# Kernel tuning notes

Measured on AMD Instinct MI355X. Metric: run time of the kernel, lower is better.

Reference implementation:

```python
import math
import jax
import jax.numpy as jnp
from jax import lax
import numpy as np


D_MODEL = 1024
BATCH = 2
SEQ = 16384
DEPTH = 2
DEC_BATCH = 16
DEC_SEQ = 2048

PLE_DIM = 256
D_FF = 2816
ROPE_THETA = 10000.0
NORM_EPS = 1e-6
Q_BLOCK = 128
N_BRANCH = 4
BRANCH_WIDTH = 256
NEG_BIG = -1e30

MLA_HEADS = 4
MLA_Q_RANK = 256
MLA_KV_RANK = 128
MLA_NOPE = 64
MLA_ROPE = 32
MLA_V = 64

DIFF_HEADS = 4
DIFF_HD = 32
DIFF_VD = 2 * DIFF_HD
DIFF_QK = 2 * DIFF_HEADS * DIFF_HD
DIFF_V_COLS = DIFF_HEADS * DIFF_VD

DN_HEADS = 4
DN_DK = 64
DN_DV = 64
DN_CONV = 5
DN_CHUNK = 64
DN_QKV = DN_HEADS * (2 * DN_DK + DN_DV)

DIL_GROUPS = ((128, 1), (512, 4), (2048, 16))
DIL_HEADS = 4
DIL_HD = 64
DIL_COLS = len(DIL_GROUPS) * DIL_HEADS * DIL_HD

IN_SIZES = (MLA_Q_RANK, MLA_KV_RANK, MLA_ROPE,
            DIFF_QK, DIFF_QK, DIFF_V_COLS,
            DN_QKV, DN_HEADS, DN_HEADS, DN_HEADS, DN_HEADS, DN_HEADS * DN_DV,
            DIL_COLS, DIL_COLS, DIL_COLS)
IN_COLS = sum(IN_SIZES)


def rmsnorm(x, g):
    xf = x.astype(jnp.float32)
    y = xf * lax.rsqrt(jnp.mean(xf * xf, axis=-1, keepdims=True) + NORM_EPS)
    return (y * g.astype(jnp.float32)).astype(x.dtype)


def l2norm(x):
    return x * lax.rsqrt(jnp.sum(x * x, axis=-1, keepdims=True) + NORM_EPS)


def swiglu(x, w1, w3, w2):
    return (jax.nn.silu(x @ w1) * (x @ w3)) @ w2


def rope(x):
    S, d = x.shape[1], x.shape[-1]
    inv = ROPE_THETA ** (-jnp.arange(0, d, 2, dtype=jnp.float32) / d)
    ang = jnp.arange(S, dtype=jnp.float32)[:, None] * inv[None, :]
    cos = jnp.cos(ang)[None, :, None, :]
    sin = jnp.sin(ang)[None, :, None, :]
    xf = x.astype(jnp.float32)
    x1, x2 = xf[..., : d // 2], xf[..., d // 2:]
    return jnp.concatenate([x1 * cos - x2 * sin, x2 * cos + x1 * sin], axis=-1).astype(x.dtype)


def split_cols(t, sizes):
    offs = np.cumsum(sizes)[:-1].tolist()
    return jnp.split(t, offs, axis=-1)


def softmax_attention(q, k, v, scale):
    B, S, H, dk = q.shape
    nb = S // Q_BLOCK
    qb = jnp.moveaxis(q.reshape(B, nb, Q_BLOCK, H, dk), 1, 0)

    def block(qi):
        s = jnp.einsum('bqhd,bkhd->bhqk', qi, k, preferred_element_type=jnp.float32) * scale
        p = jax.nn.softmax(s, axis=-1).astype(v.dtype)
        return jnp.einsum('bhqk,bkhe->bqhe', p, v)

    o = lax.map(block, qb)
    return jnp.moveaxis(o, 0, 1).reshape(B, S, H, v.shape[-1])


def mla_mixer(c_q, c_kv, k_r, q_norm, kv_norm, w_uq, w_ukv):
    B, S, _ = c_q.shape
    q = (rmsnorm(c_q, q_norm) @ w_uq).reshape(B, S, MLA_HEADS, MLA_NOPE + MLA_ROPE)
    q = jnp.concatenate([q[..., :MLA_NOPE], rope(q[..., MLA_NOPE:])], axis=-1)
    kv = (rmsnorm(c_kv, kv_norm) @ w_ukv).reshape(B, S, MLA_HEADS, MLA_NOPE + MLA_V)
    k_nope, v = kv[..., :MLA_NOPE], kv[..., MLA_NOPE:]
    k_rope = rope(k_r[:, :, None, :])
    k = jnp.concatenate([k_nope, jnp.broadcast_to(k_rope, (B, S, MLA_HEADS, MLA_ROPE))], axis=-1)
    o = softmax_attention(q, k, v, (MLA_NOPE + MLA_ROPE) ** -0.5)
    return o.reshape(B, S, MLA_HEADS * MLA_V)


def diff_mixer(q, k, v, lam, subln, lambda_init):
    B, S, _ = q.shape
    H, d = DIFF_HEADS, DIFF_HD
    q = rope(q.reshape(B, S, 2 * H, d)).reshape(B, S, H, 2, d)
    k = rope(k.reshape(B, S, 2 * H, d)).reshape(B, S, H, 2, d)
    v = v.reshape(B, S, H, DIFF_VD)
    lf = lam.astype(jnp.float32)
    lambda_full = jnp.exp(jnp.sum(lf[0] * lf[1])) - jnp.exp(jnp.sum(lf[2] * lf[3])) + lambda_init
    nb = S // Q_BLOCK
    qb = jnp.moveaxis(q.reshape(B, nb, Q_BLOCK, H, 2, d), 1, 0)

    def block(qi):
        s = jnp.einsum('bqhmd,bkhmd->bhmqk', qi, k, preferred_element_type=jnp.float32) * d ** -0.5
        p = jax.nn.softmax(s, axis=-1)
        a = (p[:, :, 0] - lambda_full * p[:, :, 1]).astype(v.dtype)
        return jnp.einsum('bhqk,bkhe->bqhe', a, v)

    o = jnp.moveaxis(lax.map(block, qb), 0, 1).reshape(B, S, H, DIFF_VD)
    o = rmsnorm(o, subln) * (1.0 - lambda_init)
    return o.reshape(B, S, H * DIFF_VD)


def short_conv(x, w):
    K, C = w.shape
    pad = (K - 1) // 2
    return lax.conv_general_dilated(x, w[:, None, :].astype(x.dtype), window_strides=(1,),
                                    padding=[(pad, pad)], dimension_numbers=('NWC', 'WIO', 'NWC'),
                                    feature_group_count=C)


def gated_delta_chunked(q, k, v, beta, g):
    B, S, H, dk = q.shape
    dv = v.shape[-1]
    C = DN_CHUNK
    N = S // C

    def chunks(t):
        return jnp.swapaxes(t.reshape((B, N, C) + t.shape[2:]), 2, 3)

    qc, kc, vc, bc = chunks(q), chunks(k), chunks(v), chunks(beta)
    gc = jnp.cumsum(chunks(g), axis=-1)
    idx = jnp.arange(C)
    incl = idx[:, None] >= idx[None, :]
    strict = idx[:, None] > idx[None, :]
    decay = jnp.exp(jnp.where(incl, gc[..., :, None] - gc[..., None, :], -jnp.inf))
    kb = kc * bc[..., None]
    a_mat = jnp.where(strict, jnp.einsum('bnhid,bnhjd->bnhij', kb, kc) * decay, 0.0)
    t_mat = a_mat + jnp.eye(C, dtype=a_mat.dtype)
    rhs = jnp.concatenate([vc * bc[..., None], kb * jnp.exp(gc)[..., None]], axis=-1)
    sol = lax.linalg.triangular_solve(t_mat, rhs, left_side=True, lower=True, unit_diagonal=True)
    u, w = sol[..., :dv], sol[..., dv:]
    intra = jnp.einsum('bnhid,bnhjd->bnhij', qc, kc) * decay
    q_dec = qc * jnp.exp(gc)[..., None]
    k_dec = kc * jnp.exp(gc[..., -1:] - gc)[..., None]
    g_last = jnp.exp(gc[..., -1])

    def step(state, xs):
        u_i, w_i, q_i, k_i, a_i, gl = xs
        v_new = u_i - jnp.einsum('bhcd,bhde->bhce', w_i, state)
        o_i = jnp.einsum('bhcd,bhde->bhce', q_i, state) + jnp.einsum('bhij,bhje->bhie', a_i, v_new)
        state = state * gl[..., None, None] + jnp.einsum('bhcd,bhce->bhde', k_i, v_new)
        return state, o_i

    xs = tuple(jnp.moveaxis(t, 1, 0) for t in (u, w, q_dec, k_dec, intra, g_last))
    state0 = jnp.zeros((B, H, dk, dv), jnp.float32)
    _, o = lax.scan(step, state0, xs)
    return jnp.transpose(o, (1, 0, 3, 2, 4)).reshape(B, S, H, dv)


def deltanet_mixer(qkv, a_f, b_f, a_b, b_b, z, conv_w, a_log, dt_bias, out_norm):
    B, S, _ = qkv.shape
    H = DN_HEADS
    act = jax.nn.silu(short_conv(qkv, conv_w))
    q, k, v = jnp.split(act, [H * DN_DK, 2 * H * DN_DK], axis=-1)
    q = l2norm(q.reshape(B, S, H, DN_DK).astype(jnp.float32)) * DN_DK ** -0.5
    k = l2norm(k.reshape(B, S, H, DN_DK).astype(jnp.float32))
    v = v.reshape(B, S, H, DN_DV).astype(jnp.float32)
    al = a_log.astype(jnp.float32)
    dtb = dt_bias.astype(jnp.float32)
    beta_f = jax.nn.sigmoid(b_f.astype(jnp.float32))
    g_f = -jnp.exp(al[0]) * jax.nn.softplus(a_f.astype(jnp.float32) + dtb[0])
    beta_b = jax.nn.sigmoid(b_b.astype(jnp.float32))
    g_b = -jnp.exp(al[1]) * jax.nn.softplus(a_b.astype(jnp.float32) + dtb[1])
    flip = lambda t: jnp.flip(t, axis=1)
    o_f = gated_delta_chunked(q, k, v, beta_f, g_f)
    o_b = flip(gated_delta_chunked(flip(q), flip(k), flip(v), flip(beta_b), flip(g_b)))
    o = rmsnorm(o_f + o_b, out_norm) * jax.nn.silu(z.reshape(B, S, H, DN_DV).astype(jnp.float32))
    return o.reshape(B, S, H * DN_DV).astype(qkv.dtype)


def dilated_window_attention(q, k, v, dilation, radius):
    B, S, H, d = q.shape
    L = S // dilation
    blk = radius
    nb = -(-L // blk)
    Lp = nb * blk
    Bp = B * dilation

    def by_residue(t):
        return jnp.transpose(t.reshape(B, L, dilation, H, d), (0, 2, 1, 3, 4)).reshape(Bp, L, H, d)

    qr = jnp.pad(by_residue(q), ((0, 0), (0, Lp - L), (0, 0), (0, 0))).reshape(Bp, nb, blk, H, d)

    def windows(t):
        tb = jnp.pad(by_residue(t), ((0, 0), (blk, Lp - L + blk), (0, 0), (0, 0))).reshape(Bp, nb + 2, blk, H, d)
        return jnp.concatenate([tb[:, :-2], tb[:, 1:-1], tb[:, 2:]], axis=2)

    kw, vw = windows(k), windows(v)
    s = jnp.einsum('bnqhd,bnkhd->bnhqk', qr, kw, preferred_element_type=jnp.float32) * d ** -0.5
    bi = jnp.arange(nb)[:, None, None] * blk
    t_idx = bi + jnp.arange(blk)[None, :, None]
    u_idx = bi - blk + jnp.arange(3 * blk)[None, None, :]
    valid = (jnp.abs(u_idx - t_idx) <= radius) & (u_idx >= 0) & (u_idx < L)
    s = jnp.where(valid[None, :, None], s, NEG_BIG)
    m = jnp.max(s, axis=-1, keepdims=True)
    e = jnp.exp(s - m)
    den = jnp.sum(e, axis=-1, keepdims=True)
    o = jnp.einsum('bnhqk,bnkhd->bnqhd', (e / den).astype(vw.dtype), vw)
    lse = (m + jnp.log(den))[..., 0]
    o = o.reshape(Bp, Lp, H, d)[:, :L]
    o = jnp.transpose(o.reshape(B, dilation, L, H, d), (0, 2, 1, 3, 4)).reshape(B, S, H, d)
    lse = jnp.transpose(lse, (0, 1, 3, 2)).reshape(Bp, Lp, H)[:, :L]
    lse = jnp.transpose(lse.reshape(B, dilation, L, H), (0, 2, 1, 3)).reshape(B, S, H)
    return o, lse


def dilated_mixer(q, k, v):
    B, S, _ = q.shape
    G = len(DIL_GROUPS)
    q = rope(q.reshape(B, S, G * DIL_HEADS, DIL_HD)).reshape(B, S, G, DIL_HEADS, DIL_HD)
    k = rope(k.reshape(B, S, G * DIL_HEADS, DIL_HD)).reshape(B, S, G, DIL_HEADS, DIL_HD)
    v = v.reshape(B, S, G, DIL_HEADS, DIL_HD)
    outs, lses = [], []
    for gi, (window, dilation) in enumerate(DIL_GROUPS):
        o_g, lse_g = dilated_window_attention(q[:, :, gi], k[:, :, gi], v[:, :, gi], dilation,
                                              window // (2 * dilation))
        outs.append(o_g.astype(jnp.float32))
        lses.append(lse_g)
    alpha = jax.nn.softmax(jnp.stack(lses, axis=0), axis=0)
    o = jnp.sum(alpha[..., None] * jnp.stack(outs, axis=0), axis=0)
    return o.reshape(B, S, DIL_HEADS * DIL_HD).astype(q.dtype)


def encoder_layer(x, p_l, w, li):
    x = x + 0.5 * swiglu(rmsnorm(x, w['norm_ff1']), w['ff1_w1'], w['ff1_w3'], w['ff1_w2'])
    h = rmsnorm(x, w['norm_mix'])
    (cq, ckv, kr, bq, bk, bv, cqkv, caf, cbf, cab, cbb, cz, dq, dk, dv) = split_cols(h @ w['w_in'], IN_SIZES)
# ... rest of the reference not shown
```

## Files before the change

kernel.hip:

```cpp
#include <hip/hip_runtime.h>
#include <hip/hip_cooperative_groups.h>
#include <stdint.h>
#include <stdio.h>
namespace cg = cooperative_groups;

typedef unsigned short bf16_t;
using bf16x8 = __attribute__((ext_vector_type(8))) short;
using bf16x4 = __attribute__((ext_vector_type(4))) short;
using f32x16 = __attribute__((ext_vector_type(16))) float;
using f32x4 = __attribute__((ext_vector_type(4))) float;
using u32x4 = __attribute__((ext_vector_type(4))) unsigned;
using u32x2 = __attribute__((ext_vector_type(2))) unsigned;

#define DI __device__ __forceinline__
#define MFMA32(a, b, c) __builtin_amdgcn_mfma_f32_32x32x16_bf16((a), (b), (c), 0, 0, 0)
#define MFMA16(a, b, c) __builtin_amdgcn_mfma_f32_16x16x32_bf16((a), (b), (c), 0, 0, 0)

constexpr int TG = 32768;
constexpr int NPR = 4608;
constexpr float EPS = 1e-6f;
constexpr float LOG2E = 1.4426950408889634f;
constexpr int C_CQ = 0, C_CKV = 256, C_BQ = 384, C_BK = 640, C_BV = 896, C_DNQKV = 1152, C_Z = 1920,
              C_DQ = 2176, C_DK = 2944, C_DV = 3712;
constexpr size_t MiB = 1048576;
constexpr size_t OFF_WB = 0, OFF_TAB = 57 * MiB, OFF_CNT = 63 * MiB, OFF_N = 64 * MiB, OFF_PR = 128 * MiB,
                 OFF_Q = 416 * MiB, OFF_K = 440 * MiB, OFF_V = 464 * MiB, OFF_AB = 480 * MiB, OFF_OD = 482 * MiB,
                 OFF_LSE = 530 * MiB, OFF_OF = 532 * MiB, OFF_OB = 548 * MiB, WS_NEED = 564 * MiB;
constexpr size_t W_FF1_1 = 0, W_FF1_3 = 2883584, W_FF1_2 = 5767168, W_IN = 8650752, W_UQ = 13369344,
                 W_UKV = 13467648, W_G = 13533184, W_B = 17727488, W_O = 18776064, W_FF2_1 = 19824640,
                 W_FF2_3 = 22708224, W_FF2_2 = 25591808, W_PG = 28475392, W_PP = 29523968;
constexpr size_t LDS_BYTES = 78336;

struct Params {
  const float* x_in[2];
  const float* p_in[2];
  const float *norm_ff1, *ff1_w1, *ff1_w3, *ff1_w2, *norm_mix, *w_in, *mla_q_norm, *mla_kv_norm, *mla_w_uq,
      *mla_w_ukv, *diff_lambda, *diff_subln, *dn_conv, *dn_a_log, *dn_dt_bias, *dn_out_norm, *w_branch, *w_gate,
      *w_out, *norm_ff2, *ff2_w1, *ff2_w3, *ff2_w2, *norm_ple, *ple_gate, *ple_proj, *norm_final;
  float* x;
  char* ws;
};

typedef const __attribute__((address_space(4))) Params CParams;
DI CParams* launder(CParams* q) { asm volatile("" : "+s"(q)); return q; }

typedef __bf16 bf2_t __attribute__((ext_vector_type(2)));
typedef float f2_t __attribute__((ext_vector_type(2)));
DI bf16_t f2bf(float x) { return __builtin_bit_cast(bf16_t, (__bf16)x); }
DI float bf2f(bf16_t b) { return __uint_as_float(((unsigned)b) << 16); }
DI unsigned pack2(float a, float b) { f2_t v = {a, b}; return __builtin_bit_cast(unsigned, __builtin_convertvector(v, bf2_t)); }
DI float wave_sum(float v) {
#pragma unroll
  for (int o = 32; o > 0; o >>= 1) v += __shfl_xor(v, o);
  return v;
}
DI float sigmoidf_(float x) { return 1.f / (1.f + __expf(-x)); }
DI float siluf_(float x) { return x / (1.f + __expf(-x)); }
DI float exp2_(float x) { return __builtin_amdgcn_exp2f(x); }
DI int opq() { int z; asm volatile("v_mov_b32 %0, 0" : "=v"(z)); return z; }
DI int crow(int r, int h2) { return (r & 3) + 8 * (r >> 2) + 4 * h2; }
DI bf16x8 pack8(float a0, float a1, float a2, float a3, float a4, float a5, float a6, float a7) {
  u32x4 u;
  u.x = pack2(a0, a1); u.y = pack2(a2, a3); u.z = pack2(a4, a5); u.w = pack2(a6, a7);
  return __builtin_bit_cast(bf16x8, u);
}
DI bf16x8 ld2x4(const bf16_t* p0, const bf16_t* p1) {
  u32x2 a = *(const u32x2*)p0, b = *(const u32x2*)p1;
  u32x4 u; u.x = a.x; u.y = a.y; u.z = b.x; u.w = b.y;
  return __builtin_bit_cast(bf16x8, u);
}
DI void store8bf(bf16_t* dst, const float* v) {
  u32x4 u; u.x = pack2(v[0], v[1]); u.y = pack2(v[2], v[3]); u.z = pack2(v[4], v[5]); u.w = pack2(v[6], v[7]);
  *(u32x4*)dst = u;
}

struct MatDesc { const float* src; bf16_t* dst; int K, ldsrc, Ndst, map; const float* rowscale; };

DI int map_col(int map, int n) {
  if (map == 0) return n;
  if (map == 1) {
    if (n < 384) return n;
    if (n < 1920) return n + 32;
    if (n < 4480) return n + 48;
    if (n < 4512) return n - 4480 + 384;
    if (n < 4528) return n - 4512 + 1952;
    return -1;
  }
  if (n < 256) return (n >> 6) * 96 + (n & 63);
  return ((n - 256) >> 5) * 96 + 64 + ((n - 256) & 31);
}

DI MatDesc get_mat(CParams& p, int l, int id) {
  bf16_t* wb = (bf16_t*)(p.ws + OFF_WB);
  MatDesc d; d.map = 0; d.rowscale = nullptr;
  const size_t FF = (size_t)1024 * 2816;
  switch (id) {
    case 0: d.src = p.ff1_w1 + l * FF; d.dst = wb + W_FF1_1; d.K = 1024; d.ldsrc = 2816; d.Ndst = 2816; break;
    case 1: d.src = p.ff1_w3 + l * FF; d.dst = wb + W_FF1_3; d.K = 1024; d.ldsrc = 2816; d.Ndst = 2816; break;
    case 2: d.src = p.ff1_w2 + l * FF; d.dst = wb + W_FF1_2; d.K = 2816; d.ldsrc = 1024; d.Ndst = 1024; break;
    case 3: d.src = p.w_in + (size_t)l * 1024 * 4528; d.dst = wb + W_IN; d.K = 1024; d.ldsrc = 4528; d.Ndst = 4608; d.map = 1; break;
    case 4: d.src = p.mla_w_uq + (size_t)l * 256 * 384; d.dst = wb + W_UQ; d.K = 256; d.ldsrc = 384; d.Ndst = 384; d.map = 2; d.rowscale = p.mla_q_norm + l * 256; break;
    case 5: d.src = p.mla_w_ukv + (size_t)l * 128 * 512; d.dst = wb + W_UKV; d.K = 128; d.ldsrc = 512; d.Ndst = 512; d.rowscale = p.mla_kv_norm + l * 128; break;
    case 6: case 7: case 8: case 9:
      d.src = p.w_gate + (size_t)(l * 4 + id - 6) * 1048576; d.dst = wb + W_G + (size_t)(id - 6) * 1048576; d.K = 1024; d.ldsrc = 1024; d.Ndst = 1024; break;
    case 10: case 11: case 12: case 13:
      d.src = p.w_branch + (size_t)(l * 4 + id - 10) * 262144; d.dst = wb + W_B + (size_t)(id - 10) * 262144; d.K = 256; d.ldsrc = 1024; d.Ndst = 1024; break;
    case 14: d.src = p.w_out + (size_t)l * 1048576; d.dst = wb + W_O; d.K = 1024; d.ldsrc = 1024; d.Ndst = 1024; break;
    case 15: d.src = p.ff2_w1 + l * FF; d.dst = wb + W_FF2_1; d.K = 1024; d.ldsrc = 2816; d.Ndst = 2816; break;
    case 16: d.src = p.ff2_w3 + l * FF; d.dst = wb + W_FF2_3; d.K = 1024; d.ldsrc = 2816; d.Ndst = 2816; break;
    case 17: d.src = p.ff2_w2 + l * FF; d.dst = wb + W_FF2_2; d.K = 2816; d.ldsrc = 1024; d.Ndst = 1024; break;
    case 18: d.src = p.ple_gate + (size_t)l * 1048576; d.dst = wb + W_PG; d.K = 1024; d.ldsrc = 1024; d.Ndst = 1024; break;
    default: d.src = p.ple_proj + (size_t)l * 262144; d.dst = wb + W_PP; d.K = 256; d.ldsrc = 1024; d.Ndst = 1024; break;
  }
  return d;
}

DI void phase_convert(CParams& p, int l, char* lds) {
  float* T = (float*)lds;
  const int tid = threadIdx.x + opq();
  for (int id = 0; id < 20; ++id) {
    MatDesc d = get_mat(p, l, id);
    const int nkt = d.K >> 6, nnt = d.Ndst >> 6, nt_all = nkt * nnt;
    for (int t = blockIdx.x; t < nt_all; t += gridDim.x) {
// ... 480 lines not shown
    for (int i = 0; i < KN; ++i) {
      const int ci = tid + 256 * i, row = ci / KCH, c = ci % KCH;
      *(u32x4*)(Ks + row * KR + c * 8) = rk[i];
    }
#pragma unroll
    for (int i = 0; i < 2; ++i) {
      const int ci = tid + 256 * i, row = ci >> 3, c = ci & 7;
      *(u32x4*)(Vs + row * 72 + c * 8) = rv[i];
    }
  };
  const int trq = (lane & 15) >> 2, trp = lane & 3, trblk = (lane >> 4) & 1;
  const int troff = (4 * h2 + trq) * 72 + 16 * trblk + 4 * trp;
  __syncthreads();
  gload(0);
  swrite(0);
  if (ntiles > 1) gload(1);
  for (int kt = 0; kt < ntiles; ++kt) {
    __syncthreads();
    if (kt + 1 < ntiles) swrite((kt + 1) & 1);
    if (kt + 2 < ntiles) gload(kt + 2);
    const bf16_t* Ks = (const bf16_t*)(lds + (kt & 1) * STAGE);
    const bf16_t* Vs = Ks + 64 * KR;
    f32x16 Sx[2];
#pragma unroll
    for (int j = 0; j < 2; ++j)
#pragma unroll
      for (int r = 0; r < 16; ++r) Sx[j][r] = 0.f;
#pragma unroll
    for (int ks = 0; ks < DK / 16; ++ks)
#pragma unroll
      for (int j = 0; j < 2; ++j) {
        const bf16x8 kf = *(const bf16x8*)(Ks + (32 * j + l31) * KR + 16 * ks + 8 * h2);
        Sx[j] = MFMA32(kf, qf[ks], Sx[j]);
      }
    if (BAND) {
#pragma unroll
      for (int j = 0; j < 2; ++j)
#pragma unroll
        for (int r = 0; r < 16; ++r) {
          const int u = u0 + 64 * kt + 32 * j + crow(r, h2);
          const int d = u - tq;
          const bool valid = (d <= 64) && (d >= -64) && (u >= 0) && (u < L);
          Sx[j][r] = valid ? Sx[j][r] : -1e30f;
        }
    }
    float mx = Sx[0][0];
#pragma unroll
    for (int j = 0; j < 2; ++j)
#pragma unroll
      for (int r = 0; r < 16; ++r) mx = fmaxf(mx, Sx[j][r]);
    mx = fmaxf(mx, __shfl_xor(mx, 32));
    const float mn = fmaxf(m, mx);
    const float alpha = exp2_(m - mn);
    const bool grew = mn > m;
    m = mn;
    float ls = 0.f;
#pragma unroll
    for (int j = 0; j < 2; ++j)
#pragma unroll
      for (int r = 0; r < 16; ++r) { const float pv = exp2_(Sx[j][r] - mn); Sx[j][r] = pv; ls += pv; }
    l = l * alpha + ls;
    if (__any(grew)) {
#pragma unroll
      for (int t = 0; t < 2; ++t)
#pragma unroll
        for (int r = 0; r < 16; ++r) O[t][r] *= alpha;
    }
#pragma unroll
    for (int j = 0; j < 2; ++j)
#pragma unroll
      for (int s = 0; s < 2; ++s) {
        const bf16x8 pf = pack8(Sx[j][8 * s], Sx[j][8 * s + 1], Sx[j][8 * s + 2], Sx[j][8 * s + 3], Sx[j][8 * s + 4],
                                Sx[j][8 * s + 5], Sx[j][8 * s + 6], Sx[j][8 * s + 7]);
#pragma unroll
        for (int t = 0; t < 2; ++t) {
          const bf16_t* vp = Vs + (32 * j + 16 * s) * 72 + 32 * t + troff;
          const bf16x8 vf = tr_pair(vp, vp + 8 * 72);
          O[t] = MFMA32(vf, pf, O[t]);
        }
      }
  }
}

DI void zeroO(f32x16 (&O)[2]) {
#pragma unroll
  for (int t = 0; t < 2; ++t)
#pragma unroll
    for (int r = 0; r < 16; ++r) O[t][r] = 0.f;
}

DI void store_o(bf16_t* dst, const f32x16 (&O)[2], int h2) {
#pragma unroll
  for (int t = 0; t < 2; ++t)
#pragma unroll
    for (int g = 0; g < 4; ++g) {
      u32x2 u; u.x = pack2(O[t][4 * g], O[t][4 * g + 1]); u.y = pack2(O[t][4 * g + 2], O[t][4 * g + 3]);
      *(u32x2*)(dst + 32 * t + 8 * g + 4 * h2) = u;
    }
}

DI void mla_item(CParams& p, int it, int S, char* lds) {
  const int tid = threadIdx.x + opq(), lane = tid & 63, w = tid >> 6, l31 = lane & 31, h2 = lane >> 5;
  const int lgq = (S == 2048) ? 4 : 7;
  const int qb = it & ((1 << lgq) - 1), bh = it >> lgq, h = bh & 3, b = bh >> 2;
  const int tokbase = b * S, gtok = tokbase + 128 * qb + 32 * w + l31;
  const bf16_t* Qb = (const bf16_t*)(p.ws + OFF_Q);
  const bf16_t* Kb = (const bf16_t*)(p.ws + OFF_K);
  const bf16_t* Vb = (const bf16_t*)(p.ws + OFF_V);
  bf16_t* Y = (bf16_t*)(p.ws + OFF_N);
  f32x16 O[2]; zeroO(O);
  float m = -1e30f, l = 0.f;
  flash_loop<96, false>(O, m, l, Qb + ((size_t)gtok * 4 + h) * 96, Kb + ((size_t)tokbase * 4 + h) * 96, 384,
                        Vb + ((size_t)tokbase * 4 + h) * 64, 256, S / 64, 0, 0, 0, lds);
  l += __shfl_xor(l, 32);
  const float il = 1.f / l;
#pragma unroll
  for (int t = 0; t < 2; ++t)
#pragma unroll
    for (int r = 0; r < 16; ++r) O[t][r] *= il;
  store_o(Y + (size_t)gtok * 1024 + h * 64, O, h2);
}

DI void diff_item(CParams& p, int layer, int it, int S, char* lds) {
  const int tid = threadIdx.x + opq(), lane = tid & 63, w = tid >> 6, l31 = lane & 31, h2 = lane >> 5;
  const int lgq = (S == 2048) ? 4 : 7;
  const int qb = it & ((1 << lgq) - 1), bh = it >> lgq, h = bh & 3, b = bh >> 2;
  const int tokbase = b * S, gtok = tokbase + 128 * qb + 32 * w + l31;
  const bf16_t* PR = (const bf16_t*)(p.ws + OFF_PR);
  bf16_t* Y = (bf16_t*)(p.ws + OFF_N);
  const float* lam = p.diff_lambda + layer * 128;
  float s1 = 0.f, s2 = 0.f;
  if (lane < 32) { s1 = lam[lane] * lam[32 + lane]; s2 = lam[64 + lane] * lam[96 + lane]; }
  s1 = wave_sum(s1); s2 = wave_sum(s2);
  const float lambda_init = layer ? 0.35550907f : 0.2f;
  const float lambda_full = expf(s1) - expf(s2) + lambda_init;
  f32x16 of[2]; zeroO(of);
  for (int mp = 0; mp < 2; ++mp) {
    f32x16 O[2]; zeroO(O);
    float m = -1e30f, l = 0.f;
    flash_loop<32, false>(O, m, l, PR + (size_t)gtok * NPR + C_BQ + (2 * h + mp) * 32,
                          PR + (size_t)tokbase * NPR + C_BK + (2 * h + mp) * 32, NPR,
                          PR + (size_t)tokbase * NPR + C_BV + h * 64, NPR, S / 64, 0, 0, 0, lds);
    l += __shfl_xor(l, 32);
    const float cf = (mp == 0 ? 1.f : -lambda_full) / l;
#pragma unroll
    for (int t = 0; t < 2; ++t)
#pragma unroll
      for (int r = 0; r < 16; ++r) of[t][r] += cf * O[t][r];
  }
  float ss = 0.f;
#pragma unroll
  for (int t = 0; t < 2; ++t)
#pragma unroll
    for (int r = 0; r < 16; ++r) ss += of[t][r] * of[t][r];
  ss += __shfl_xor(ss, 32);
  const float rs = rsqrtf(ss * (1.f / 64.f) + EPS) * (1.f - lambda_init);
  const float* sg = p.diff_subln + layer * 64;
#pragma unroll
  for (int t = 0; t < 2; ++t)
#pragma unroll
    for (int r = 0; r < 16; ++r) of[t][r] *= rs * sg[32 * t + crow(r, h2)];
  store_o(Y + (size_t)gtok * 1024 + 256 + h * 64, of, h2);
}

DI void dil_item(CParams& p, int it, int S, int B, char* lds) {
  const int tid = threadIdx.x + opq(), lane = tid & 63, w = tid >> 6, l31 = lane & 31, h2 = lane >> 5;
  const int lgS = (S == 2048) ? 11 : 14, lgB = (B == 16) ? 4 : 1;
  const int rq = it & ((1 << (lgS - 7)) - 1);
  int rest = it >> (lgS - 7);
  const int head = rest & 3; rest >>= 2;
  const int b = rest & (B - 1), g = rest >> lgB;
  const int lgd = 2 * g, dil = 1 << lgd;
  const int L = S >> lgd, lgnqb = lgS - lgd - 7;
  const int res = rq >> lgnqb, qb = rq & ((1 << lgnqb) - 1);
  const int tokbase = b * S;
  const int tq = 128 * qb + 32 * w + l31;
  const int gtok = tokbase + tq * dil + res;
  const bf16_t* PR = (const bf16_t*)(p.ws + OFF_PR);
  bf16_t* OD = (bf16_t*)(p.ws + OFF_OD);
  float* LSE = (float*)(p.ws + OFF_LSE);
  f32x16 O[2]; zeroO(O);
  float m = -1e30f, l = 0.f;
  const int hc = (g * 4 + head) * 64;
  flash_loop<64, true>(O, m, l, PR + (size_t)gtok * NPR + C_DQ + hc, PR + (size_t)(tokbase + res) * NPR + C_DK + hc,
                       (size_t)dil * NPR, PR + (size_t)(tokbase + res) * NPR + C_DV + hc, (size_t)dil * NPR, 4, tq,
                       128 * qb - 64, L, lds);
  l += __shfl_xor(l, 32);
  const float il = 1.f / l;
#pragma unroll
  for (int t = 0; t < 2; ++t)
#pragma unroll
    for (int r = 0; r < 16; ++r) O[t][r] *= il;
  store_o(OD + ((size_t)g * TG + gtok) * 256 + head * 64, O, h2);
  if (h2 == 0) LSE[((size_t)g * TG + gtok) * 4 + head] = m + __log2f(l);
}

constexpr size_t DN_QK_OFF = OFF_OD;
constexpr size_t DN_GC_OFF = OFF_OD + 32 * MiB;
constexpr size_t DN_UW_OFF = OFF_Q;

DI void dn_prep_item(CParams& p, int layer, int it, int S, char* lds) {
  const int tid = threadIdx.x + opq(), lane = tid & 63, w = tid >> 6, l15 = lane & 15, g4 = lane >> 4;
  const int NC = S / 64;
  const int ch = it % NC, bh = it / NC, h = bh & 3, b = bh >> 2;
  const int tokbase = b * S, s0 = ch * 64;
  const bf16_t* PR = (const bf16_t*)(p.ws + OFF_PR);
  const float* AB = (const float*)(p.ws + OFF_AB);
  bf16_t* QKg = (bf16_t*)(p.ws + DN_QK_OFF) + ((size_t)bh * NC + ch) * 8192;
  bf16_t* raw = (bf16_t*)lds;
  float* convw = (float*)(lds + 27200);
  float* RU = (float*)lds;
  float* RW = (float*)(lds + 16384);
  float* Am = (float*)(lds + 32768);
  bf16_t* Kimg = (bf16_t*)(lds + 50176);
  bf16_t* Qimg = (bf16_t*)(lds + 59392);
  float* gcs = (float*)(lds + 68608);
  float* betas = gcs + 128;
  const float* cw = p.dn_conv + (size_t)layer * 5 * 768;
  {
    u32x4 rawreg[7];
    float cwr[4];
#pragma unroll
    for (int k = 0; k < 7; ++k) {
      const int ci = tid + 256 * k;
      const int rr = ci / 24, c = ci % 24, seg = c >> 3, c8 = c & 7;
      const int s = s0 + rr - 2;
      rawreg[k] = u32x4{0u, 0u, 0u, 0u};
      if (ci < 68 * 24 && s >= 0 && s < S)
        rawreg[k] = *(const u32x4*)(PR + (size_t)(tokbase + s) * NPR + C_DNQKV + seg * 256 + h * 64 + c8 * 8);
    }
#pragma unroll
    for (int k = 0; k < 4; ++k) {
      const int i = tid + 256 * k;
      cwr[k] = 0.f;
      if (i < 960) { const int j = i / 192, c = i % 192; cwr[k] = cw[j * 768 + (c >> 6) * 256 + h * 64 + (c & 63)]; }
    }
#pragma unroll
    for (int k = 0; k < 7; ++k) {
      const int ci = tid + 256 * k;
      const int rr = ci / 24, c = ci % 24, seg = c >> 3, c8 = c & 7;
      if (ci < 68 * 24) *(u32x4*)(raw + rr * 200 + seg * 64 + c8 * 8) = rawreg[k];
    }
#pragma unroll
    for (int k = 0; k < 4; ++k) { const int i = tid + 256 * k; if (i < 960) convw[i] = cwr[k]; }
  }
  if (tid < 128) {
    const int d = tid >> 6, pl = tid & 63;
    const int i = d ? 63 - pl : pl;
    const size_t tok = (size_t)tokbase + s0 + i;
    const float Aexp = expf(p.dn_a_log[layer * 8 + d * 4 + h]);
    const float a = AB[tok * 16 + d * 8 + h] + p.dn_dt_bias[layer * 8 + d * 4 + h];
    const float bb = AB[tok * 16 + d * 8 + 4 + h];
    const float sp = fmaxf(a, 0.f) + __logf(1.f + __expf(-fabsf(a)));
    float g = -Aexp * sp;
#pragma unroll
    for (int o = 1; o < 64; o <<= 1) { const float tv = __shfl_up(g, o); if (lane >= o) g += tv; }
    gcs[tid] = g;
    betas[tid] = sigmoidf_(bb);
    float* GC = (float*)(p.ws + DN_GC_OFF) + (((size_t)bh * 2 + d) * NC + ch) * 64;
    GC[pl] = g;
  }
  __syncthreads();
  const int pp = tid >> 2, cgp = tid & 3;
  float kv[16], vv[16];
  {
    float qv[16];
#pragma unroll
    for (int seg = 0; seg < 3; ++seg) {
      float acc[16];
#pragma unroll
      for (int c = 0; c < 16; ++c) acc[c] = 0.f;
#pragma unroll
      for (int j = 0; j < 5; ++j) {
        const bf16_t* rp = raw + (pp + j) * 200 + seg * 64 + 16 * cgp;
        const float* wp = convw + j * 192 + seg * 64 + 16 * cgp;
        const u32x4 u0 = *(const u32x4*)rp, u1 = *(const u32x4*)(rp + 8);
        const unsigned uu[8] = {u0.x, u0.y, u0.z, u0.w, u1.x, u1.y, u1.z, u1.w};
#pragma unroll
        for (int e = 0; e < 8; ++e) {
          acc[2 * e] += wp[2 * e] * __uint_as_float(uu[e] << 16);
          acc[2 * e + 1] += wp[2 * e + 1] * __uint_as_float(uu[e] & 0xffff0000u);
// ... 353 lines not shown
    unsigned* bar = b.bar;
    __builtin_amdgcn_s_waitcnt(0);
    unsigned nloc = b.st[0], nx = b.st[1];
    if (nloc == 0u) { xcd_barrier_complete(bar, b.x, nloc, nx); b.st[0] = nloc; b.st[1] = nx; }
    const unsigned old = xb_add(&bar[XB_XSUB(b.x)], 1u);
    const unsigned gen = old / nloc;
    if (old + 1u == (gen + 1u) * nloc) {
      __builtin_amdgcn_fence(__ATOMIC_RELEASE, "agent");
      asm volatile("s_waitcnt vmcnt(0)" ::: "memory");
      const unsigned og = xb_add(&bar[XB_TOP], 1u);
      const unsigned tg = og / nx;
      if (og + 1u == (tg + 1u) * nx) xb_add(&bar[XB_TOPGEN], 1u);
      else XB_SPIN(xb_ld(&bar[XB_TOPGEN]) == tg, bar);
      __builtin_amdgcn_fence(__ATOMIC_ACQUIRE, "agent");
      xb_add(&bar[XB_XGEN(b.x)], 1u);
      asm volatile("s_waitcnt vmcnt(0)" ::: "memory");
    } else {
      XB_SPIN(xb_ld(&bar[XB_XGEN(b.x)]) == gen, bar);
      __builtin_amdgcn_fence(__ATOMIC_ACQUIRE, "agent");
      asm volatile("s_waitcnt vmcnt(0)" ::: "memory");
    }
  }
  __syncthreads();
}

#ifndef REP_MIX
#define REP_MIX 1
#endif
#ifndef REP_GEMM
#define REP_GEMM 1
#endif
__global__ void __launch_bounds__(256, 2) mega(Params pk) {
  extern __shared__ __attribute__((aligned(16))) char lds[];
  __shared__ uint4 sh_words;
  cg::grid_group grid = cg::this_grid();
  CParams* kp = (CParams*)__builtin_amdgcn_kernarg_segment_ptr();
  if (threadIdx.x == 0) sh_words = make_uint4(0u, 0u, 0u, 0u);
  __syncthreads();
  XcdBarrier xb;
  { CParams& p = *launder(kp); xb = xcd_barrier_post((unsigned*)(p.ws + OFF_BAR), (volatile LAS unsigned*)&sh_words); }
#define s_item (((volatile int*)&sh_words)[2])
#define GSYNC() xcd_barrier(xb)
#define PP_ CParams& p = *launder(kp); const bf16_t* wb = (const bf16_t*)(p.ws + OFF_WB); bf16_t* Nb = (bf16_t*)(p.ws + OFF_N); \
            bf16_t* PRb = (bf16_t*)(p.ws + OFF_PR); bf16_t* Npb = (bf16_t*)(p.ws + OFF_Q); bf16_t* PB = (bf16_t*)(p.ws + OFF_OD); \
            float* xg = p.x + (size_t)grp * TG * 1024; (void)wb; (void)Nb; (void)PRb; (void)Npb; (void)PB; (void)xg;
  { CParams& p = *launder(kp); phase_init(p, lds); }
  grid.sync();
  for (int layer = 0; layer < 2; ++layer) {
    if (layer > 0) { CParams& p = *launder(kp); phase_convert(p, layer, lds); GSYNC(); }
    for (int grp = 0; grp < 2; ++grp) {
      const int S = grp ? 2048 : 16384, B = grp ? 16 : 2;
      const float* xsrc0 = nullptr;
      { CParams& p = *launder(kp); xsrc0 = layer == 0 ? p.x_in[grp] : p.x + (size_t)grp * TG * 1024; }
      { PP_ phase_norm(xsrc0, p.norm_ff1 + layer * 1024, Nb, nullptr, nullptr); }
      GSYNC();
      for (int rep = 0; rep < REP_GEMM; ++rep) {
        { PP_ phase_ffn_a(Nb, wb + W_FF1_1, wb + W_FF1_3, PRb, lds); }
        GSYNC();
      }
      { PP_ phase_gemm_resid(PRb, 2816, wb + W_FF1_2, xsrc0, xg, 0.5f, lds); }
      GSYNC();
      { PP_ phase_norm(xg, p.norm_mix + layer * 1024, Nb, nullptr, nullptr); }
      GSYNC();
      for (int rep = 0; rep < REP_GEMM; ++rep) {
        { PP_ phase_proj(p, Nb, wb + W_IN, S, lds); }
        GSYNC();
      }
      {
        PP_
        int* c0 = (int*)(p.ws + OFF_CNT) + (layer * 2 + grp) * 4;
        for (;;) {
          __syncthreads();
          if (threadIdx.x == 0) s_item = atomicAdd(c0, 1);
          __syncthreads();
          const int it = s_item;
          if (it >= 2048) break;
          dn_prep_item(p, layer, it, S, lds);
        }
      }
      GSYNC();
      {
        PP_
        int* c1 = (int*)(p.ws + OFF_CNT) + (layer * 2 + grp) * 4 + 1;
        const int nDN = B * 8, total = nDN + 1024;
        for (;;) {
          __syncthreads();
          if (threadIdx.x == 0) s_item = atomicAdd(c1, 1);
          __syncthreads();
          int it = s_item;
          if (it >= total) break;
          if (it < nDN) { dn_scan_chain(p, it, S, lds); continue; }
          diff_item(p, layer, it - nDN, S, lds);
        }
      }
      GSYNC();
      {
        PP_
        int* c2 = (int*)(p.ws + OFF_CNT) + (layer * 2 + grp) * 4 + 2;
        const int nDil = 3072, total = nDil + 256 * 7;
        for (;;) {
          __syncthreads();
          if (threadIdx.x == 0) s_item = atomicAdd(c2, 1);
          __syncthreads();
          int it = s_item;
          if (it >= total) break;
          if (it < nDil) { dil_item(p, it, S, B, lds); continue; }
          it -= nDil;
          mla_up_tile(p, it / 7, it % 7, S, lds);
        }
      }
      GSYNC();
      {
        PP_
        int* c3 = (int*)(p.ws + OFF_CNT) + (layer * 2 + grp) * 4 + 3;
        for (;;) {
          __syncthreads();
          if (threadIdx.x == 0) s_item = atomicAdd(c3, 1);
          __syncthreads();
          const int it = s_item;
          if (it >= 1024) break;
          mla_item(p, it, S, lds);
        }
      }
      GSYNC();
      { PP_ phase_combine(p, layer, xg); }
      GSYNC();
      for (int rep = 0; rep < REP_GEMM; ++rep) {
        { PP_ phase_merge(Npb, Nb, wb + W_G, wb + W_B, PRb, lds); }
        GSYNC();
      }
      { PP_ phase_gemm_resid(PRb, 1024, wb + W_O, xg, xg, 1.0f, lds); }
      GSYNC();
      { PP_ phase_norm(xg, p.norm_ff2 + layer * 1024, Nb, nullptr, nullptr); }
      GSYNC();
      for (int rep = 0; rep < REP_GEMM; ++rep) {
        { PP_ phase_ffn_a(Nb, wb + W_FF2_1, wb + W_FF2_3, PRb, lds); }
        GSYNC();
      }
      { PP_ phase_gemm_resid(PRb, 2816, wb + W_FF2_2, xg, xg, 0.5f, lds); }
      GSYNC();
      { PP_ phase_norm(xg, p.norm_ple + layer * 1024, Nb, p.p_in[grp] + (size_t)layer * TG * 256, PB); }
      GSYNC();
      { PP_ phase_ple(Nb, PB, wb + W_PG, wb + W_PP, xg, lds); }
      GSYNC();
    }
  }
  { CParams& p = *launder(kp); phase_final_norm(p.x, p.norm_final); }
}

extern "C" void kernel_launch(void* const* d_in, const int* in_sizes, int n_in, void* d_out, int out_size, void* d_ws,
                              size_t ws_size, hipStream_t stream) {
  (void)in_sizes; (void)n_in; (void)out_size;
  Params p{};
  p.x_in[0] = (const float*)d_in[0]; p.x_in[1] = (const float*)d_in[1];
  p.p_in[0] = (const float*)d_in[2]; p.p_in[1] = (const float*)d_in[3];
  p.norm_ff1 = (const float*)d_in[4]; p.ff1_w1 = (const float*)d_in[5]; p.ff1_w3 = (const float*)d_in[6];
  p.ff1_w2 = (const float*)d_in[7]; p.norm_mix = (const float*)d_in[8]; p.w_in = (const float*)d_in[9];
  p.mla_q_norm = (const float*)d_in[10]; p.mla_kv_norm = (const float*)d_in[11]; p.mla_w_uq = (const float*)d_in[12];
  p.mla_w_ukv = (const float*)d_in[13]; p.diff_lambda = (const float*)d_in[14]; p.diff_subln = (const float*)d_in[15];
  p.dn_conv = (const float*)d_in[16]; p.dn_a_log = (const float*)d_in[17]; p.dn_dt_bias = (const float*)d_in[18];
  p.dn_out_norm = (const float*)d_in[19]; p.w_branch = (const float*)d_in[20]; p.w_gate = (const float*)d_in[21];
  p.w_out = (const float*)d_in[22]; p.norm_ff2 = (const float*)d_in[23]; p.ff2_w1 = (const float*)d_in[24];
  p.ff2_w3 = (const float*)d_in[25]; p.ff2_w2 = (const float*)d_in[26]; p.norm_ple = (const float*)d_in[27];
  p.ple_gate = (const float*)d_in[28]; p.ple_proj = (const float*)d_in[29]; p.norm_final = (const float*)d_in[30];
  p.x = (float*)d_out;
  p.ws = (char*)d_ws;
  static int grid_blocks = 0;
  if (!grid_blocks) {
    int dev = 0, cus = 0, per_cu = 0;
    hipGetDevice(&dev);
    hipDeviceGetAttribute(&cus, hipDeviceAttributeMultiprocessorCount, dev);
    hipFuncSetAttribute((const void*)mega, hipFuncAttributeMaxDynamicSharedMemorySize, (int)LDS_BYTES);
    hipOccupancyMaxActiveBlocksPerMultiprocessor(&per_cu, mega, 256, LDS_BYTES);
    if (per_cu < 1) per_cu = 1;
    grid_blocks = cus * per_cu;
  }
  if (ws_size < WS_NEED) {
    fprintf(stderr, "workspace too small: %zu < %zu\n", ws_size, (size_t)WS_NEED);
    return;
  }
  (void)hipMemsetAsync((char*)d_ws + OFF_BAR, 0, XCD_BAR_WORDS * 4, stream);
  void* args[] = {&p};
  hipError_t e = hipLaunchCooperativeKernel((void*)mega, dim3(grid_blocks), dim3(256), args, LDS_BYTES, stream);
  if (e != hipSuccess) fprintf(stderr, "cooperative launch failed: %s (grid %d)\n", hipGetErrorString(e), grid_blocks);
}
```

Measured before the change: 20.44 ms.

## Fuse differential attention's two softmax passes and co-schedule dilated attention with DeltaNet scan

```diff
diff --git a/kernel.hip b/kernel.hip
--- a/kernel.hip
+++ b/kernel.hip
@@ -39,6 +39,7 @@
       *w_out, *norm_ff2, *ff2_w1, *ff2_w3, *ff2_w2, *norm_ple, *ple_gate, *ple_proj, *norm_final;
   float* x;
   char* ws;
+  long long big_ws;
 };
 
 typedef const __attribute__((address_space(4))) Params CParams;
@@ -685,6 +686,110 @@
   }
 }
 
+DI void flash_loop_diff(f32x16 (&O0)[2], f32x16 (&O1)[2], float& m0, float& l0, float& m1, float& l1,
+                        const bf16_t* __restrict__ qrow, const bf16_t* __restrict__ kbase, size_t kstride,
+                        const bf16_t* __restrict__ vbase, size_t vstride, int ntiles, char* lds) {
+  const int tid = threadIdx.x + opq(), lane = tid & 63, l31 = lane & 31, h2 = lane >> 5;
+  constexpr int KR = 72;
+  constexpr int STAGE = 64 * KR * 2 + 64 * 72 * 2;
+  bf16x8 qf0[2], qf1[2];
+#pragma unroll
+  for (int ks = 0; ks < 2; ++ks) {
+    qf0[ks] = *(const bf16x8*)(qrow + 16 * ks + 8 * h2);
+    qf1[ks] = *(const bf16x8*)(qrow + 32 + 16 * ks + 8 * h2);
+  }
+  u32x4 rk[2], rv[2];
+  auto gload = [&](int kt) {
+#pragma unroll
+    for (int i = 0; i < 2; ++i) {
+      const int ci = tid + 256 * i, row = ci >> 3, c = ci & 7;
+      const int rr = 64 * kt + row;
+      rk[i] = *(const u32x4*)(kbase + (size_t)rr * kstride + c * 8);
+      rv[i] = *(const u32x4*)(vbase + (size_t)rr * vstride + c * 8);
+    }
+  };
+  auto swrite = [&](int st) {
+    bf16_t* Ks = (bf16_t*)(lds + st * STAGE);
+    bf16_t* Vs = Ks + 64 * KR;
+#pragma unroll
+    for (int i = 0; i < 2; ++i) {
+      const int ci = tid + 256 * i, row = ci >> 3, c = ci & 7;
+      *(u32x4*)(Ks + row * KR + c * 8) = rk[i];
+      *(u32x4*)(Vs + row * 72 + c * 8) = rv[i];
+    }
+  };
+  const int trq = (lane & 15) >> 2, trp = lane & 3, trblk = (lane >> 4) & 1;
+  const int troff = (4 * h2 + trq) * 72 + 16 * trblk + 4 * trp;
+  __syncthreads();
+  gload(0);
+  swrite(0);
+  if (ntiles > 1) gload(1);
+  for (int kt = 0; kt < ntiles; ++kt) {
+    __syncthreads();
+    if (kt + 1 < ntiles) swrite((kt + 1) & 1);
+    if (kt + 2 < ntiles) gload(kt + 2);
+    const bf16_t* Ks = (const bf16_t*)(lds + (kt & 1) * STAGE);
+    const bf16_t* Vs = Ks + 64 * KR;
+    bf16x8 pf[2][2][2];
+#pragma unroll
+    for (int mp = 0; mp < 2; ++mp) {
+      f32x16 Sx[2];
+#pragma unroll
+      for (int j = 0; j < 2; ++j)
+#pragma unroll
+        for (int r = 0; r < 16; ++r) Sx[j][r] = 0.f;
+#pragma unroll
+      for (int ks = 0; ks < 2; ++ks)
+#pragma unroll
+        for (int j = 0; j < 2; ++j) {
+          const bf16x8 kf = *(const bf16x8*)(Ks + (32 * j + l31) * KR + 32 * mp + 16 * ks + 8 * h2);
+          Sx[j] = MFMA32(kf, mp == 0 ? qf0[ks] : qf1[ks], Sx[j]);
+        }
+      float& m = mp == 0 ? m0 : m1;
+      float& l = mp == 0 ? l0 : l1;
+      float mx = Sx[0][0];
+#pragma unroll
+      for (int j = 0; j < 2; ++j)
+#pragma unroll
+        for (int r = 0; r < 16; ++r) mx = fmaxf(mx, Sx[j][r]);
+      mx = fmaxf(mx, __shfl_xor(mx, 32));
+      const float mn = fmaxf(m, mx);
+      const float alpha = exp2_(m - mn);
+      const bool grew = mn > m;
+      m = mn;
+      float ls = 0.f;
+#pragma unroll
+      for (int j = 0; j < 2; ++j)
+#pragma unroll
+        for (int r = 0; r < 16; ++r) { const float pv = exp2_(Sx[j][r] - mn); Sx[j][r] = pv; ls += pv; }
+      l = l * alpha + ls;
+      if (__any(grew)) {
+#pragma unroll
+        for (int t = 0; t < 2; ++t)
+#pragma unroll
+          for (int r = 0; r < 16; ++r) { if (mp == 0) O0[t][r] *= alpha; else O1[t][r] *= alpha; }
+      }
+#pragma unroll
+      for (int j = 0; j < 2; ++j)
+#pragma unroll
+        for (int s = 0; s < 2; ++s)
+          pf[mp][j][s] = pack8(Sx[j][8 * s], Sx[j][8 * s + 1], Sx[j][8 * s + 2], Sx[j][8 * s + 3], Sx[j][8 * s + 4],
+                               Sx[j][8 * s + 5], Sx[j][8 * s + 6], Sx[j][8 * s + 7]);
+    }
+#pragma unroll
+    for (int j = 0; j < 2; ++j)
+#pragma unroll
+      for (int s = 0; s < 2; ++s)
+#pragma unroll
+        for (int t = 0; t < 2; ++t) {
+          const bf16_t* vp = Vs + (32 * j + 16 * s) * 72 + 32 * t + troff;
+          const bf16x8 vf = tr_pair(vp, vp + 8 * 72);
+          O0[t] = MFMA32(vf, pf[0][j][s], O0[t]);
+          O1[t] = MFMA32(vf, pf[1][j][s], O1[t]);
+        }
+  }
+}
+
 DI void zeroO(f32x16 (&O)[2]) {
 #pragma unroll
   for (int t = 0; t < 2; ++t)
@@ -737,19 +842,20 @@
   s1 = wave_sum(s1); s2 = wave_sum(s2);
   const float lambda_init = layer ? 0.35550907f : 0.2f;
   const float lambda_full = expf(s1) - expf(s2) + lambda_init;
-  f32x16 of[2]; zeroO(of);
-  for (int mp = 0; mp < 2; ++mp) {
-    f32x16 O[2]; zeroO(O);
-    float m = -1e30f, l = 0.f;
-    flash_loop<32, false>(O, m, l, PR + (size_t)gtok * NPR + C_BQ + (2 * h + mp) * 32,
-                          PR + (size_t)tokbase * NPR + C_BK + (2 * h + mp) * 32, NPR,
-                          PR + (size_t)tokbase * NPR + C_BV + h * 64, NPR, S / 64, 0, 0, 0, lds);
-    l += __shfl_xor(l, 32);
-    const float cf = (mp == 0 ? 1.f : -lambda_full) / l;
+  f32x16 of[2], O1[2];
+  zeroO(of); zeroO(O1);
+  {
+    float m0 = -1e30f, l0 = 0.f, m1 = -1e30f, l1 = 0.f;
+    flash_loop_diff(of, O1, m0, l0, m1, l1, PR + (size_t)gtok * NPR + C_BQ + (2 * h) * 32,
+                    PR + (size_t)tokbase * NPR + C_BK + (2 * h) * 32, NPR, PR + (size_t)tokbase * NPR + C_BV + h * 64, NPR,
+                    S / 64, lds);
+    l0 += __shfl_xor(l0, 32);
+    l1 += __shfl_xor(l1, 32);
+    const float c0 = 1.f / l0, c1 = -lambda_full / l1;
 #pragma unroll
     for (int t = 0; t < 2; ++t)
 #pragma unroll
-      for (int r = 0; r < 16; ++r) of[t][r] += cf * O[t][r];
+      for (int r = 0; r < 16; ++r) of[t][r] = c0 * of[t][r] + c1 * O1[t][r];
   }
   float ss = 0.f;
 #pragma unroll
@@ -798,8 +904,9 @@
   if (h2 == 0) LSE[((size_t)g * TG + gtok) * 4 + head] = m + __log2f(l);
 }
 
-constexpr size_t DN_QK_OFF = OFF_OD;
-constexpr size_t DN_GC_OFF = OFF_OD + 32 * MiB;
+constexpr size_t OFF_X2 = 564 * MiB, WS_BIG = 597 * MiB;
+#define DN_QK_OFF (p.big_ws ? OFF_X2 : OFF_OD)
+#define DN_GC_OFF ((p.big_ws ? OFF_X2 : OFF_OD) + 32 * MiB)
 constexpr size_t DN_UW_OFF = OFF_Q;
 
 DI void dn_prep_item(CParams& p, int layer, int it, int S, char* lds) {
@@ -1319,7 +1426,7 @@
       {
         PP_
         int* c1 = (int*)(p.ws + OFF_CNT) + (layer * 2 + grp) * 4 + 1;
-        const int nDN = B * 8, total = nDN + 1024;
+        const int nDN = B * 8, nDilX2 = p.big_ws ? 3072 : 0, total = nDN + 1024 + nDilX2;
         for (;;) {
           __syncthreads();
           if (threadIdx.x == 0) s_item = atomicAdd(c1, 1);
@@ -1327,14 +1434,16 @@
           int it = s_item;
           if (it >= total) break;
           if (it < nDN) { dn_scan_chain(p, it, S, lds); continue; }
-          diff_item(p, layer, it - nDN, S, lds);
+          it -= nDN;
+          if (it < 1024) { diff_item(p, layer, it, S, lds); continue; }
+          dil_item(p, it - 1024, S, B, lds);
         }
       }
       GSYNC();
       {
         PP_
         int* c2 = (int*)(p.ws + OFF_CNT) + (layer * 2 + grp) * 4 + 2;
-        const int nDil = 3072, total = nDil + 256 * 7;
+        const int nDil = p.big_ws ? 0 : 3072, total = nDil + 256 * 7;
         for (;;) {
           __syncthreads();
           if (threadIdx.x == 0) s_item = atomicAdd(c2, 1);
@@ -1402,6 +1511,7 @@
   p.ple_gate = (const float*)d_in[28]; p.ple_proj = (const float*)d_in[29]; p.norm_final = (const float*)d_in[30];
   p.x = (float*)d_out;
   p.ws = (char*)d_ws;
+  p.big_ws = (ws_size >= WS_BIG) ? 1 : 0;
   static int grid_blocks = 0;
   if (!grid_blocks) {
     int dev = 0, cus = 0, per_cu = 0;
```

Measured after the change: 20.16 ms. About the same (-1.4%).
